# Performance work log

Measured on AMD Instinct MI355X. Metric: run time of the kernel, lower is better.

The kernel has to match this reference:

```python
import math
import jax, jax.numpy as jnp
from jax import lax

D_MODEL = 1024
BATCH = 8
SEQ = 4096
DEPTH = 2

GRID_W = 64
CTX_LEN = 256

RET_HEADS = 4
RET_DK = 128
RET_DV = 256
RET_CHUNK = 128
RET_QK = RET_HEADS * RET_DK
RET_V = RET_HEADS * RET_DV

GLA_HEADS = 4
GLA_DK = 128
GLA_DV = 256
GLA_RANK = 16
GLA_CHUNK = 64
GLA_LOGIT_NORM = 16.0
GLA_QK = GLA_HEADS * GLA_DK
GLA_V = GLA_HEADS * GLA_DV

ROPE_BASE = 10000.0
EPS = 1e-6

IN_SPLITS = (RET_QK, RET_QK, RET_V, RET_V, GLA_QK, GLA_QK, GLA_V, GLA_V, GLA_RANK, D_MODEL, D_MODEL)
IN_WIDTH = 2 * RET_QK + 2 * RET_V + 2 * GLA_QK + 2 * GLA_V + GLA_RANK + 2 * D_MODEL


def rms_norm(x, gain):
    xf = x.astype(jnp.float32)
    y = xf * lax.rsqrt(jnp.mean(xf * xf, axis=-1, keepdims=True) + EPS)
    return (y * gain.astype(jnp.float32)).astype(x.dtype)


def modulation(cvec, w_ada, b_ada):
    m = jax.nn.silu(cvec) @ w_ada + b_ada
    return jnp.split(m, 3, axis=-1)


def split_columns(p):
    idx, acc = [], 0
    for w in IN_SPLITS[:-1]:
        acc += w
        idx.append(acc)
    return jnp.split(p, idx, axis=-1)


def to_heads(t, n_heads):
    b, l, w = t.shape
    return t.reshape(b, l, n_heads, w // n_heads).transpose(0, 2, 1, 3)


def from_heads(t):
    b, h, l, d = t.shape
    return t.transpose(0, 2, 1, 3).reshape(b, l, h * d)


def flip(t):
    return jnp.flip(t, axis=2)


def axial_rotary(rows):
    r_idx, c_idx = jnp.meshgrid(jnp.arange(rows), jnp.arange(GRID_W), indexing="ij")
    r_idx = r_idx.reshape(-1).astype(jnp.float32)
    c_idx = c_idx.reshape(-1).astype(jnp.float32)
    n_freq = RET_DK // 4
    inv_freq = ROPE_BASE ** (-jnp.arange(n_freq, dtype=jnp.float32) / n_freq)
    ang_r = r_idx[:, None] * inv_freq
    ang_c = c_idx[:, None] * inv_freq
    ang = jnp.stack([ang_r, ang_r, ang_c, ang_c], axis=1).reshape(-1, RET_DK)
    return jnp.cos(ang), jnp.sin(ang)


def apply_rotary(t, cos, sin):
    tr = t.reshape(*t.shape[:-1], 2, 2, RET_DK // 4)
    rot = jnp.concatenate([-tr[..., 1:, :], tr[..., :1, :]], axis=-2).reshape(t.shape)
    return t * cos + rot * sin


def retention_chunked(q, k, v, log_gamma, state0, strict):
    b, nh, seq, dk = q.shape
    dv = v.shape[-1]
    n = seq // RET_CHUNK
    qc = q.reshape(b, nh, n, RET_CHUNK, dk)
    kc = k.reshape(b, nh, n, RET_CHUNK, dk)
    vc = v.reshape(b, nh, n, RET_CHUNK, dv)
    pos = jnp.arange(RET_CHUNK, dtype=jnp.float32)
    diff = pos[:, None] - pos[None, :]
    keep = (diff > 0) if strict else (diff >= 0)
    decay = jnp.where(keep, jnp.exp(log_gamma[:, None, None] * jnp.where(keep, diff, 0.0)), 0.0)
    scores = jnp.einsum("bhnid,bhnjd->bhnij", qc, kc) * decay[None, :, None]
    intra = jnp.einsum("bhnij,bhnje->bhnie", scores, vc)
    lgv = log_gamma[None, :, None, None, None]
    k_dec = kc * jnp.exp(lgv * (RET_CHUNK - 1.0 - pos)[:, None])
    kv_chunk = jnp.einsum("bhncd,bhnce->bhnde", k_dec, vc)
    gamma_chunk = jnp.exp(log_gamma * RET_CHUNK)[None, :, None, None]

    def step(s, kv):
        return gamma_chunk * s + kv, s

    s_final, s_prev = lax.scan(step, state0, jnp.moveaxis(kv_chunk, 2, 0))
    s_prev = jnp.moveaxis(s_prev, 0, 2)
    q_dec = qc * jnp.exp(lgv * (pos + 1.0)[:, None])
    inter = jnp.einsum("bhncd,bhnde->bhnce", q_dec, s_prev)
    return (intra + inter).reshape(b, nh, seq, dv), s_final


def gla_chunked(q, k, v, log_a, state0, strict):
    b, nh, seq, dk = q.shape
    dv = v.shape[-1]
    n = seq // GLA_CHUNK
    qc = q.reshape(b, nh, n, GLA_CHUNK, dk)
    kc = k.reshape(b, nh, n, GLA_CHUNK, dk)
    vc = v.reshape(b, nh, n, GLA_CHUNK, dv)
    g = jnp.cumsum(log_a.reshape(b, nh, n, GLA_CHUNK, dk), axis=3)
    g_ref = g[:, :, :, GLA_CHUNK // 2 - 1:GLA_CHUNK // 2, :]
    g_last = g[:, :, :, -1:, :]
    q_rel = qc * jnp.exp(g - g_ref)
    k_rel = kc * jnp.exp(g_ref - g)
    pos = jnp.arange(GLA_CHUNK)
    keep = (pos[:, None] > pos[None, :]) if strict else (pos[:, None] >= pos[None, :])
    scores = jnp.where(keep, jnp.einsum("bhnid,bhnjd->bhnij", q_rel, k_rel), 0.0)
    intra = jnp.einsum("bhnij,bhnje->bhnie", scores, vc)
    kv_chunk = jnp.einsum("bhncd,bhnce->bhnde", kc * jnp.exp(g_last - g), vc)
    chunk_decay = jnp.exp(g_last[:, :, :, 0, :])

    def step(s, inp):
        a, kv = inp
        return a[..., None] * s + kv, s

    s_final, s_prev = lax.scan(step, state0, (jnp.moveaxis(chunk_decay, 2, 0), jnp.moveaxis(kv_chunk, 2, 0)))
    s_prev = jnp.moveaxis(s_prev, 0, 2)
    inter = jnp.einsum("bhncd,bhnde->bhnce", qc * jnp.exp(g), s_prev)
    return (intra + inter).reshape(b, nh, seq, dv), s_final


def gla_log_decay(z, w_up, b_up):
    logit = (z @ w_up + b_up).astype(jnp.float32)
    return to_heads(jax.nn.log_sigmoid(logit) / GLA_LOGIT_NORM, GLA_HEADS)


def token_mixers(u, w_in, ret_decay, gla_w_up, gla_b_up, rotary, init_states):
    p = u @ w_in
    rq, rk, rv, rg, gq, gk, gv, gg, glr, ma, mb = split_columns(p)
    s_rf0, s_rb0, s_gf0, s_gb0 = init_states
    rq = to_heads(rq, RET_HEADS) * RET_DK ** -0.5
    rk = to_heads(rk, RET_HEADS)
    if rotary is not None:
        cos, sin = rotary
        rq = apply_rotary(rq, cos, sin)
        rk = apply_rotary(rk, cos, sin)
    rv = to_heads(rv, RET_HEADS)
    log_gamma = jnp.log1p(-jnp.exp(ret_decay.astype(jnp.float32)))
    ret_f, s_rf = retention_chunked(rq, rk, rv, log_gamma[0], s_rf0, False)
    ret_b, s_rb = retention_chunked(flip(rq), flip(rk), flip(rv), log_gamma[1], s_rb0, True)
    ret = ret_f + flip(ret_b)
    gq = to_heads(gq, GLA_HEADS) * GLA_DK ** -0.5
    gk = to_heads(gk, GLA_HEADS)
    gv = to_heads(gv, GLA_HEADS)
    log_a_f = gla_log_decay(glr, gla_w_up[0], gla_b_up[0])
    log_a_b = gla_log_decay(glr, gla_w_up[1], gla_b_up[1])
    gla_f, s_gf = gla_chunked(gq, gk, gv, log_a_f, s_gf0, False)
    gla_b, s_gb = gla_chunked(flip(gq), flip(gk), flip(gv), flip(log_a_b), s_gb0, True)
    gla = gla_f + flip(gla_b)
    return (ret, gla, rg, gg, ma, mb), (s_rf, s_rb, s_gf, s_gb)


def head_group_norm(o, gain):
    of = o.astype(jnp.float32)
    mu = jnp.mean(of, axis=-1, keepdims=True)
    var = jnp.mean(jnp.square(of - mu), axis=-1, keepdims=True)
    return from_heads((of - mu) * lax.rsqrt(var + EPS)) * gain.astype(jnp.float32)


def head_rms_norm(o, gain):
    of = o.astype(jnp.float32)
    y = of * lax.rsqrt(jnp.mean(of * of, axis=-1, keepdims=True) + EPS)
    return from_heads(y) * gain.astype(jnp.float32)


def merge_branches(parts, ret_norm_gain, gla_norm_gain, w_branch_ret, w_branch_gla, w_out):
    ret, gla, rg, gg, ma, mb = parts
    dtype = rg.dtype
    y_ret = (head_group_norm(ret, ret_norm_gain).astype(dtype) * jax.nn.silu(rg)) @ w_branch_ret
    y_gla = (head_rms_norm(gla, gla_norm_gain).astype(dtype) * jax.nn.silu(gg)) @ w_branch_gla
    merged = jax.nn.sigmoid(ma) * y_ret + jax.nn.sigmoid(mb) * y_gla
    return merged @ w_out


def setup_inputs(seed: int = 0) -> dict:
    key = jax.random.key(seed)
    ks = jax.random.split(key, 18)

    def normal(k, shape, scale):
        return scale * jax.random.normal(k, shape, jnp.float32)

    ret_decay_base = -math.log(2.0) * (5.0 + jnp.arange(RET_HEADS, dtype=jnp.float32))
    return {
        "x": normal(ks[0], (BATCH, SEQ, D_MODEL), 1.0),
        "c": normal(ks[1], (BATCH, D_MODEL), 1.0),
        "ctx": normal(ks[2], (BATCH, CTX_LEN, D_MODEL), 1.0),
        "c_ctx": normal(ks[3], (D_MODEL,), 1.0),
        "norm_gain": 1.0 + normal(ks[4], (DEPTH, D_MODEL), 0.1),
        "w_ada": normal(ks[5], (DEPTH, D_MODEL, 3 * D_MODEL), 0.5 * D_MODEL ** -0.5),
        "b_ada": normal(ks[6], (DEPTH, 3 * D_MODEL), 0.02),
        "w_in": normal(ks[7], (DEPTH, D_MODEL, IN_WIDTH), D_MODEL ** -0.5),
        "ret_decay": ret_decay_base + normal(ks[8], (DEPTH, 2, RET_HEADS), 0.05),
        "gla_w_up": normal(ks[9], (DEPTH, 2, GLA_RANK, GLA_QK), GLA_RANK ** -0.5),
        "gla_b_up": normal(ks[10], (DEPTH, 2, GLA_QK), 0.1),
        "ret_norm_gain": 1.0 + normal(ks[11], (DEPTH, RET_V), 0.1),
        "gla_norm_gain": 1.0 + normal(ks[12], (DEPTH, GLA_V), 0.1),
        "w_branch_ret": normal(ks[13], (DEPTH, RET_V, D_MODEL), RET_V ** -0.5),
        "w_branch_gla": normal(ks[14], (DEPTH, GLA_V, D_MODEL), GLA_V ** -0.5),
        "w_out": normal(ks[15], (DEPTH, D_MODEL, D_MODEL), D_MODEL ** -0.5),
        "final_norm_gain": 1.0 + normal(ks[16], (D_MODEL,), 0.1),
    }


def reference(x, c, ctx, c_ctx, norm_gain, w_ada, b_ada, w_in, ret_decay, gla_w_up, gla_b_up,
              ret_norm_gain, gla_norm_gain, w_branch_ret, w_branch_gla, w_out, final_norm_gain):
    batch, n_latent = x.shape[0], x.shape[1]
    rows = n_latent // GRID_W
    rotary = axial_rotary(rows)
    zero_states = (
        jnp.zeros((batch, RET_HEADS, RET_DK, RET_DV), jnp.float32),
        jnp.zeros((batch, RET_HEADS, RET_DK, RET_DV), jnp.float32),
        jnp.zeros((batch, GLA_HEADS, GLA_DK, GLA_DV), jnp.float32),
        jnp.zeros((batch, GLA_HEADS, GLA_DK, GLA_DV), jnp.float32),
    )
    h_lat, h_ctx = x, ctx
    for l in range(DEPTH):
        shift_x, scale_x, gate_x = modulation(c, w_ada[l], b_ada[l])
        shift_c, scale_c, gate_c = modulation(c_ctx, w_ada[l], b_ada[l])
        u_ctx = rms_norm(h_ctx, norm_gain[l]) * (1.0 + scale_c) + shift_c
        ctx_parts, ctx_states = token_mixers(u_ctx, w_in[l], ret_decay[l], gla_w_up[l], gla_b_up[l],
                                             None, zero_states)
        u_lat = rms_norm(h_lat, norm_gain[l]) * (1.0 + scale_x[:, None, :]) + shift_x[:, None, :]
        lat_parts, _ = token_mixers(u_lat, w_in[l], ret_decay[l], gla_w_up[l], gla_b_up[l],
                                    rotary, ctx_states)
        h_lat = h_lat + gate_x[:, None, :] * merge_branches(
            lat_parts, ret_norm_gain[l], gla_norm_gain[l], w_branch_ret[l], w_branch_gla[l], w_out[l])
        if l < DEPTH - 1:
            h_ctx = h_ctx + gate_c * merge_branches(
                ctx_parts, ret_norm_gain[l], gla_norm_gain[l], w_branch_ret[l], w_branch_gla[l], w_out[l])
    return rms_norm(h_lat, final_norm_gain)
```

## Files before the change

### kernel.hip

```cpp
#include <hip/hip_runtime.h>
#include <hip/hip_cooperative_groups.h>
#include <cstdio>
namespace cg = cooperative_groups;

typedef unsigned short u16;
using bf16x8 = __attribute__((ext_vector_type(8))) short;
using bf16x4 = __attribute__((ext_vector_type(4))) short;
using f32x4  = __attribute__((ext_vector_type(4))) float;

#define NTHREADS 512
#define DM 1024
#define NB 8
#define SEQL 4096
#define CTXL 256
#define MLAT 32768
#define MCTX 2048
#define MTOT 34816
#define INW 8208

#define OFF_S    0ull
#define OFF_RG   (OFF_S   + (size_t)MTOT * 4096 * 2)
#define OFF_U    (OFF_RG  + (size_t)MTOT * 2048 * 2)
#define OFF_WT   (OFF_U   + (size_t)MTOT * 1024 * 2)
#define WT_ROWS  11392
#define OFF_GLR  (OFF_WT  + (size_t)WT_ROWS * 1024 * 2)
#define OFF_HCTX (OFF_GLR + (size_t)MTOT * 16 * 4)
#define OFF_MOD  (OFF_HCTX+ (size_t)MCTX * 1024 * 4)
#define OFF_ROT  (OFF_MOD + (size_t)2 * 9 * 3072 * 4)
#define OFF_BAR  (OFF_ROT + (size_t)64 * 32 * 2 * 4)
#define OFF_END  (OFF_BAR + 16384)

#define WT_SCAN 0
#define WT_GATE 4224
#define WT_BRR  8320
#define WT_BRG  9344
#define WT_OUT  10368

#define XB_LDS_OFF 161792
#define LDS_BYTES 161808
#define SCAN_GB   80896

struct Params {
  const float* x; const float* c; const float* ctx; const float* c_ctx;
  const float* norm_gain; const float* w_ada; const float* b_ada; const float* w_in;
  const float* ret_decay; const float* gla_w_up; const float* gla_b_up;
  const float* ret_norm_gain; const float* gla_norm_gain;
  const float* w_br_ret; const float* w_br_gla; const float* w_out; const float* final_gain;
  float* out; char* ws;
};

__device__ __forceinline__ u16 f2bf(float f) {
  __bf16 h = (__bf16)f;
  return *(u16*)&h;
}
__device__ __forceinline__ float bf2f(u16 h) { return __uint_as_float(((unsigned)h) << 16); }
__device__ __forceinline__ float sigmoidf_(float x) { return __builtin_amdgcn_rcpf(1.f + __expf(-x)); }
__device__ __forceinline__ float siluf_(float x) { return x * __builtin_amdgcn_rcpf(1.f + __expf(-x)); }

__device__ __forceinline__ int opaque_tid() { int t = threadIdx.x; asm volatile("" : "+v"(t)); return t; }

__device__ __forceinline__ float wave_sum(float v, int lane) {
#pragma unroll
  for (int o = 32; o > 0; o >>= 1)
    v += __int_as_float(__builtin_amdgcn_ds_bpermute((lane ^ o) << 2, __float_as_int(v)));
  return v;
}

__device__ __forceinline__ const float* wt_src(const Params& p, int l, int n, int& ld) {
  if (n < WT_GATE) {
    int tile = n >> 7, cc = n & 127;
    int col;
    if (tile < 8) {
      int d = (cc & 64) | ((cc & 16) << 1) | ((cc & 32) >> 1) | (cc & 15);
      col = tile * 128 + d;
    } else if (tile < 16) col = 1024 + (tile - 8) * 128 + cc;
    else if (tile < 24) col = 3072 + (tile - 16) * 128 + cc;
    else if (tile < 32) col = 4096 + (tile - 24) * 128 + cc;
    else { if (cc >= 16) { ld = 0; return nullptr; } col = 6144 + cc; }
    ld = INW; return p.w_in + (size_t)l * DM * INW + col;
  } else if (n < WT_BRR) {
    int g = n - WT_GATE; int col;
    if (g < 1024) col = 2048 + g;
    else if (g < 2048) col = 5120 + (g - 1024);
    else if (g < 3072) col = 6160 + (g - 2048);
    else col = 7184 + (g - 3072);
    ld = INW; return p.w_in + (size_t)l * DM * INW + col;
  } else if (n < WT_BRG) { ld = DM; return p.w_br_ret + (size_t)l * DM * DM + (n - WT_BRR); }
  else if (n < WT_OUT)   { ld = DM; return p.w_br_gla + (size_t)l * DM * DM + (n - WT_BRG); }
  else                   { ld = DM; return p.w_out    + (size_t)l * DM * DM + (n - WT_OUT); }
}

#define WT_UNITS (178 * 4)
__device__ __forceinline__ void wt_unit(const Params& p, int l, int unit, char* smem) {
  float* tile = (float*)smem;
  int nb = unit >> 2, kg = unit & 3;
  int tid = opaque_tid();
  int n0 = nb * 64, kbase = kg * 256;
  float v[4][8];
  {
    int nl = tid & 63, kq = tid >> 6;
    int ld; const float* src = wt_src(p, l, n0 + nl, ld);
#pragma unroll
    for (int q = 0; q < 4; ++q)
#pragma unroll
      for (int i = 0; i < 8; ++i) v[q][i] = src ? src[(size_t)(kbase + q * 64 + kq + 8 * i) * ld] : 0.f;
  }
  u16* wt = (u16*)(p.ws + OFF_WT);
#pragma unroll
  for (int q = 0; q < 4; ++q) {
    __syncthreads();
    {
      int nl = tid & 63, kq = tid >> 6;
#pragma unroll
      for (int i = 0; i < 8; ++i) tile[(kq + 8 * i) * 65 + nl] = v[q][i];
    }
    __syncthreads();
    {
      int nl = tid >> 3, kq = tid & 7;
      bf16x8 o;
#pragma unroll
      for (int j = 0; j < 8; ++j) o[j] = (short)f2bf(tile[(kq * 8 + j) * 65 + nl]);
      *(bf16x8*)(wt + (size_t)(n0 + nl) * 1024 + kbase + q * 64 + kq * 8) = o;
    }
  }
  __syncthreads();
}

__device__ __forceinline__ void mod_unit(const Params& p, int unit, char* smem) {
  float* sc = (float*)smem;
  float* red = sc + 9 * 1024;
  int l = unit / 48, jb = unit % 48;
  int tid = opaque_tid();
  for (int i = tid; i < 9 * 1024; i += NTHREADS) {
    int r = i >> 10, k = i & 1023;
    float v = (r < 8) ? p.c[r * 1024 + k] : p.c_ctx[k];
    sc[i] = siluf_(v);
  }
  __syncthreads();
  int jl = tid & 63, kg = tid >> 6;
  int j = jb * 64 + jl;
  float acc[9];
#pragma unroll
  for (int r = 0; r < 9; ++r) acc[r] = 0.f;
  const float* w = p.w_ada + (size_t)l * DM * 3072 + j;
#pragma unroll 16
  for (int k = kg * 128; k < kg * 128 + 128; ++k) {
    float wv = w[(size_t)k * 3072];
#pragma unroll
    for (int r = 0; r < 9; ++r) acc[r] += sc[r * 1024 + k] * wv;
  }
#pragma unroll
  for (int r = 0; r < 9; ++r) red[(kg * 9 + r) * 64 + jl] = acc[r];
  __syncthreads();
  float* mod = (float*)(p.ws + OFF_MOD);
  for (int i = tid; i < 9 * 64; i += NTHREADS) {
    int r = i >> 6, jj = i & 63;
    float s = 0.f;
#pragma unroll
    for (int g = 0; g < 8; ++g) s += red[(g * 9 + r) * 64 + jj];
    mod[((size_t)l * 9 + r) * 3072 + jb * 64 + jj] = s + p.b_ada[l * 3072 + jb * 64 + jj];
  }
  __syncthreads();
}

__device__ __forceinline__ void rot_unit(const Params& p) {
  float* rot = (float*)(p.ws + OFF_ROT);
  for (int i = opaque_tid(); i < 64 * 32; i += NTHREADS) {
    int pos = i >> 5, f = i & 31;
    float inv = exp2f(-(float)f * (13.287712379549449f / 32.f));
    float ang = (float)pos * inv;
    rot[i * 2] = __cosf(ang);
    rot[i * 2 + 1] = __sinf(ang);
  }
}

__device__ __forceinline__ void phase_u(const Params& p, int l) {
  const int tid = opaque_tid(); int wave = tid >> 6, lane = tid & 63;
  const float* mod = (const float*)(p.ws + OFF_MOD) + (size_t)l * 9 * 3072;
  const float* gain = p.norm_gain + l * DM;
  u16* U = (u16*)(p.ws + OFF_U);
  for (int row = (blockIdx.x * 8 + wave) * 4; row < MTOT; row += gridDim.x * 32) {
    const float* h; int r;
    if (row < MLAT) { h = (l == 0 ? p.x : p.out) + (size_t)row * DM; r = row >> 12; }
    else { int cr = row - MLAT; h = (l == 0 ? p.ctx : (const float*)(p.ws + OFF_HCTX)) + (size_t)cr * DM; r = 8; }
    float4 v[4][4]; float ss[4];
#pragma unroll
    for (int q = 0; q < 4; ++q) {
      ss[q] = 0.f;
#pragma unroll
      for (int i = 0; i < 4; ++i) v[q][i] = *(const float4*)(h + q * DM + i * 256 + lane * 4);
    }
#pragma unroll
    for (int q = 0; q < 4; ++q) {
#pragma unroll
      for (int i = 0; i < 4; ++i) ss[q] += v[q][i].x * v[q][i].x + v[q][i].y * v[q][i].y + v[q][i].z * v[q][i].z + v[q][i].w * v[q][i].w;
      ss[q] = rsqrtf(wave_sum(ss[q], lane) * (1.f / 1024.f) + 1e-6f);
    }
    const float* sh = mod + r * 3072;
#pragma unroll
    for (int i = 0; i < 4; ++i) {
      int cidx = i * 256 + lane * 4;
      float4 g = *(const float4*)(gain + cidx);
      float4 s = *(const float4*)(sh + cidx);
      float4 sc = *(const float4*)(sh + 1024 + cidx);
      g.x *= (1.f + sc.x); g.y *= (1.f + sc.y); g.z *= (1.f + sc.z); g.w *= (1.f + sc.w);
#pragma unroll
      for (int q = 0; q < 4; ++q) {
        bf16x4 o;
        o[0] = (short)f2bf(v[q][i].x * ss[q] * g.x + s.x);
        o[1] = (short)f2bf(v[q][i].y * ss[q] * g.y + s.y);
        o[2] = (short)f2bf(v[q][i].z * ss[q] * g.z + s.z);
        o[3] = (short)f2bf(v[q][i].w * ss[q] * g.w + s.w);
        *(bf16x4*)(U + (size_t)(row + q) * DM + cidx) = o;
      }
    }
  }
}

__device__ __forceinline__ void phase_final(const Params& p) {
  const int tid = opaque_tid(); int wave = tid >> 6, lane = tid & 63;
  for (int row = (blockIdx.x * 8 + wave) * 4; row < MLAT; row += gridDim.x * 32) {
    float* h = p.out + (size_t)row * DM;
    float4 v[4][4]; float ss[4];
#pragma unroll
    for (int q = 0; q < 4; ++q) {
      ss[q] = 0.f;
#pragma unroll
      for (int i = 0; i < 4; ++i) v[q][i] = *(const float4*)(h + q * DM + i * 256 + lane * 4);
    }
#pragma unroll
    for (int q = 0; q < 4; ++q) {
#pragma unroll
      for (int i = 0; i < 4; ++i) ss[q] += v[q][i].x * v[q][i].x + v[q][i].y * v[q][i].y + v[q][i].z * v[q][i].z + v[q][i].w * v[q][i].w;
      ss[q] = rsqrtf(wave_sum(ss[q], lane) * (1.f / 1024.f) + 1e-6f);
    }
#pragma unroll
    for (int i = 0; i < 4; ++i) {
      int cidx = i * 256 + lane * 4;
      float4 g = *(const float4*)(p.final_gain + cidx);
#pragma unroll
      for (int q = 0; q < 4; ++q) {
        float4 o;
        o.x = v[q][i].x * ss[q] * g.x; o.y = v[q][i].y * ss[q] * g.y; o.z = v[q][i].z * ss[q] * g.z; o.w = v[q][i].w * ss[q] * g.w;
        *(float4*)(h + q * DM + cidx) = o;
      }
    }
  }
}

#define PG8_LAS __attribute__((address_space(3)))
typedef unsigned u32x4 __attribute__((ext_vector_type(4)));
namespace pg8 {
constexpr int BM = 256, BK = 64, HALF = 128, HTB = HALF * BK * 2, STAGE_BYTES = 8 * HTB, NXCD = 8, WGM = 8;
__device__ __forceinline__ int lds_byte(int r, int c) { const int st = (r >> 4) * 2 + (c >> 5), rr = r & 15, cc = c & 31, ob = rr * 64 + cc * 2; return st * 1024 + (ob ^ (((ob >> 9) & 1) << 5)); }
__device__ __forceinline__ void stage_rc(int b, int& R, int& C) { const int st = b / 1024, sb = b % 1024, swz = sb ^ (((sb >> 9) & 1) << 5); R = (st >> 1) * 16 + swz / 64; C = (st & 1) * 32 + (swz % 64) / 2; }
__device__ __forceinline__ int perm32(int rho) { const int n = rho >> 4, i = rho & 15; return 8 * (i >> 2) + 4 * n + (i & 3); }
struct Unit { int pm, pn; };
struct Gemm { const u16* A; const u16* Bt; int lda; int M, N, K; };
struct StaticOrder {
  int nM, nN, nwg, G, c;
  __device__ void init(int M, int N, int G_, int c_) { nM = M / BM; nN = N / BM; nwg = nM * nN; G = G_; c = c_; }
  __device__ bool next(int i, Unit& u) const {
    const long L = (long)i * G + c; if (L >= nwg) return false;
    int wgid = (int)L; { const int q = nwg / NXCD, r = nwg % NXCD, xcd = wgid % NXCD, off = wgid / NXCD; wgid = (xcd < r ? xcd * (q + 1) : r * (q + 1) + (xcd - r) * q) + off; }
    const int nig = WGM * nN, gid = wgid / nig, fm = gid * WGM, gsz = (nM - fm) < WGM ? (nM - fm) : WGM;
    u.pm = fm + ((wgid % nig) % gsz); u.pn = (wgid % nig) / gsz; return true;
  }
};
typedef __attribute__((ext_vector_type(2))) float cvt_f2_t;
typedef __attribute__((ext_vector_type(2))) __bf16 cvt_b2_t;
__device__ __forceinline__ unsigned cvt_pk_bf16(float lo, float hi) { cvt_f2_t f = {lo, hi}; cvt_b2_t r = __builtin_convertvector(f, cvt_b2_t); return __builtin_bit_cast(unsigned, r); }

template <class Epi>
__device__ __forceinline__ void gemm_phase(PG8_LAS unsigned char* lds, const Gemm g, const StaticOrder& S, const Epi& E, const int tid) {
  const int wid = __builtin_amdgcn_readfirstlane(tid >> 6), lane = tid & 63, wr = wid >> 2, wc = wid & 3, fr = lane & 15, fq = lane >> 4;
  const int K = g.K, nt = K / BK;
  unsigned voffA[2], voffB[2];
#pragma unroll
  for (int i = 0; i < 2; ++i) { int R, C; stage_rc(tid * 16 + i * 8192, R, C); const int Rb = Epi::PERM ? ((R & ~31) + perm32(R & 31)) : R;
    voffA[i] = (unsigned)(R * g.lda + C) * 2u; voffB[i] = (unsigned)(Rb * K + C) * 2u; }
  const size_t kstep = (size_t)(BK * 2);
// ... 121 lines not shown
#pragma unroll
          for (int m = 0; m < 4; ++m) {
            const unsigned rl = rl0 + ai * 128 + m * 16;
            const float4 c0 = cs[m][0], c1 = cs[m][1], c2 = cs[m][2], c3 = cs[m][3];
            const f32x4 v0 = acc[ai][bj][m][0], v1 = acc[ai][bj][m][1];
            f32x4 p0, p1;
#pragma unroll
            for (int j = 0; j < 4; ++j) { p0[j] = xlane32(v0[j], lane); p1[j] = xlane32(v1[j], lane); }
            f32x4 o0, o1;
            o0[0] = (v0[0] * c0.x + sgn * p0[0] * c0.y) * scl; o0[1] = (v0[1] * c0.z + sgn * p0[1] * c0.w) * scl;
            o0[2] = (v0[2] * c1.x + sgn * p0[2] * c1.y) * scl; o0[3] = (v0[3] * c1.z + sgn * p0[3] * c1.w) * scl;
            o1[0] = (v1[0] * c2.x + sgn * p1[0] * c2.y) * scl; o1[1] = (v1[1] * c2.z + sgn * p1[1] * c2.w) * scl;
            o1[2] = (v1[2] * c3.x + sgn * p1[2] * c3.y) * scl; o1[3] = (v1[3] * c3.z + sgn * p1[3] * c3.w) * scl;
            *(u32x4*)(Sb + rl * 4096u + cb) = pack8v(o0, o1);
            __builtin_amdgcn_sched_barrier(0);
          }
        }
      } else {
#pragma unroll
        for (int ai = 0; ai < 2; ++ai)
#pragma unroll
          for (int m = 0; m < 4; ++m) {
            const unsigned rl = rl0 + ai * 128 + m * 16;
            *(u32x4*)(Sb + rl * 4096u + cb) = pack8v(acc[ai][bj][m][0] * scl, acc[ai][bj][m][1] * scl);
            __builtin_amdgcn_sched_barrier(0);
          }
      }
    }
  }
};

struct EpiGate {
  static constexpr bool PERM = true;
  const u16* RG; const float* stats; u16* S; const float* rgain; const float* ggain;
  __device__ __forceinline__ void operator()(const f32x4 (&acc)[2][2][4][2], const pg8::Unit& u, int wr, int wc, int fr, int fq, int lane) const {
    u16* Sb = S + (size_t)u.pm * 256 * 4096;
    unsigned rl0 = wr * 64 + fr; asm volatile("" : "+v"(rl0));
    if (u.pn < 8) {
      const int branch = u.pn >> 2, head = u.pn & 3;
      const u16* RGb = RG + (size_t)u.pm * 256 * 2048 + branch * 1024;
      const float* stb = stats + (size_t)u.pm * 256 * 16 + (branch * 4 + head) * 2;
      const float* gain = branch ? ggain : rgain;
#pragma unroll
      for (int bj = 0; bj < 2; ++bj) {
        const unsigned cb = head * 256 + bj * 128 + wc * 32 + fq * 8;
        const float4 g0 = *(const float4*)(gain + cb), g1 = *(const float4*)(gain + cb + 4);
#pragma unroll
        for (int ai = 0; ai < 2; ++ai) {
        float2 stv[4]; bf16x8 xrv[4];
#pragma unroll
        for (int q = 0; q < 4; ++q) {
          const unsigned rl = rl0 + ai * 128 + q * 16;
          stv[q] = *(const float2*)(stb + rl * 16u);
          xrv[q] = *(const bf16x8*)(RGb + rl * 2048u + cb);
        }
        __builtin_amdgcn_sched_barrier(0);
#pragma unroll
          for (int m = 0; m < 4; ++m) {
            const unsigned rl = rl0 + ai * 128 + m * 16;
            const float2 st = stv[m];
            const bf16x8 xr = xrv[m];
            f32x4 v0 = acc[ai][bj][m][0], v1 = acc[ai][bj][m][1];
            asm volatile("" : "+v"(v0), "+v"(v1));
            f32x4 o0, o1;
            o0[0] = (bf2f((u16)xr[0]) * st.x + st.y) * g0.x * siluf_(v0[0]); o0[1] = (bf2f((u16)xr[1]) * st.x + st.y) * g0.y * siluf_(v0[1]);
            o0[2] = (bf2f((u16)xr[2]) * st.x + st.y) * g0.z * siluf_(v0[2]); o0[3] = (bf2f((u16)xr[3]) * st.x + st.y) * g0.w * siluf_(v0[3]);
            o1[0] = (bf2f((u16)xr[4]) * st.x + st.y) * g1.x * siluf_(v1[0]); o1[1] = (bf2f((u16)xr[5]) * st.x + st.y) * g1.y * siluf_(v1[1]);
            o1[2] = (bf2f((u16)xr[6]) * st.x + st.y) * g1.z * siluf_(v1[2]); o1[3] = (bf2f((u16)xr[7]) * st.x + st.y) * g1.w * siluf_(v1[3]);
            *(u32x4*)(Sb + rl * 4096u + 2048u + branch * 1024 + cb) = pack8v(o0, o1);
            __builtin_amdgcn_sched_barrier(0);
          }
        }
      }
    } else {
#pragma unroll
      for (int bj = 0; bj < 2; ++bj) {
        const unsigned cb = (u.pn - 8) * 256 + bj * 128 + wc * 32 + fq * 8;
#pragma unroll
        for (int ai = 0; ai < 2; ++ai)
#pragma unroll
          for (int m = 0; m < 4; ++m) {
            const unsigned rl = rl0 + ai * 128 + m * 16;
            f32x4 v0 = acc[ai][bj][m][0], v1 = acc[ai][bj][m][1];
            asm volatile("" : "+v"(v0), "+v"(v1));
            f32x4 o0, o1;
#pragma unroll
            for (int j = 0; j < 4; ++j) { o0[j] = sigmoidf_(v0[j]); o1[j] = sigmoidf_(v1[j]); }
            *(u32x4*)(Sb + rl * 4096u + cb) = pack8v(o0, o1);
            __builtin_amdgcn_sched_barrier(0);
          }
      }
    }
  }
};

struct EpiMerge {
  static constexpr bool PERM = true;
  const u16* S; u16* MG; int pass;
  __device__ __forceinline__ void operator()(const f32x4 (&acc)[2][2][4][2], const pg8::Unit& u, int wr, int wc, int fr, int fq, int lane) const {
    const u16* Sb = S + (size_t)u.pm * 256 * 4096 + pass * 1024;
    u16* MGb = MG + (size_t)u.pm * 256 * 1024;
    unsigned rl0 = wr * 64 + fr; asm volatile("" : "+v"(rl0));
#pragma unroll
    for (int bj = 0; bj < 2; ++bj) {
      const unsigned cb = u.pn * 256 + bj * 128 + wc * 32 + fq * 8;
#pragma unroll
      for (int ai = 0; ai < 2; ++ai) {
      bf16x8 gtv[4], oldv_[4];
#pragma unroll
      for (int q = 0; q < 4; ++q) {
        const unsigned rl = rl0 + ai * 128 + q * 16;
        gtv[q] = *(const bf16x8*)(Sb + rl * 4096u + cb);
        if (pass) oldv_[q] = *(const bf16x8*)(MGb + rl * 1024u + cb);
      }
      __builtin_amdgcn_sched_barrier(0);
#pragma unroll
        for (int m = 0; m < 4; ++m) {
          const unsigned rl = rl0 + ai * 128 + m * 16;
          const bf16x8 gt = gtv[m];
          f32x4 o0 = acc[ai][bj][m][0], o1 = acc[ai][bj][m][1];
#pragma unroll
          for (int j = 0; j < 4; ++j) { o0[j] *= bf2f((u16)gt[j]); o1[j] *= bf2f((u16)gt[4 + j]); }
          if (pass) {
            const bf16x8 old = oldv_[m];
#pragma unroll
            for (int j = 0; j < 4; ++j) { o0[j] += bf2f((u16)old[j]); o1[j] += bf2f((u16)old[4 + j]); }
          }
          *(u32x4*)(MGb + rl * 1024u + cb) = pack8v(o0, o1);
            __builtin_amdgcn_sched_barrier(0);
        }
      }
    }
  }
};

struct EpiOut {
  static constexpr bool PERM = false;
  const float* x_lat; const float* x_ctx; float* o_lat; float* o_ctx; const float* mod;
  __device__ __forceinline__ void operator()(const f32x4 (&acc)[2][2][4][2], const pg8::Unit& u, int wr, int wc, int fr, int fq, int lane) const {
    const float* hin; float* hout; int rmod;
    if (u.pm < 128) { hin = x_lat + (size_t)u.pm * 256 * DM; hout = o_lat + (size_t)u.pm * 256 * DM; rmod = u.pm >> 4; }
    else { hin = x_ctx + (size_t)(u.pm - 128) * 256 * DM; hout = o_ctx + (size_t)(u.pm - 128) * 256 * DM; rmod = 8; }
    const float* gate = mod + rmod * 3072 + 2048;
    unsigned rl0 = wr * 64 + fr; asm volatile("" : "+v"(rl0));
#pragma unroll
    for (int bj = 0; bj < 2; ++bj)
#pragma unroll
      for (int n = 0; n < 2; ++n) {
        const unsigned cb = u.pn * 256 + bj * 128 + wc * 32 + n * 16 + fq * 4;
        const float4 g = *(const float4*)(gate + cb);
        float4 hv[8];
#pragma unroll
        for (int q = 0; q < 8; ++q) hv[q] = *(const float4*)(hin + (rl0 + (q >> 2) * 128 + (q & 3) * 16) * 1024u + cb);
        __builtin_amdgcn_sched_barrier(0);
#pragma unroll
        for (int ai = 0; ai < 2; ++ai)
#pragma unroll
          for (int m = 0; m < 4; ++m) {
            const unsigned o = (rl0 + ai * 128 + m * 16) * 1024u + cb;
            const float4 h = hv[ai * 4 + m];
            const f32x4 v = acc[ai][bj][m][n];
            *(float4*)(hout + o) = make_float4(h.x + g.x * v[0], h.y + g.y * v[1], h.z + g.z * v[2], h.w + g.w * v[3]);
          }
      }
  }
};

__device__ __forceinline__ void phase_stats(const Params& p, int l) {
  const int tid = opaque_tid(); const int wave = tid >> 6, lane = tid & 63;
  const u16* RG = (const u16*)(p.ws + OFF_RG);
  float* ST = (float*)(p.ws + OFF_STATS);
  const int nrows = (l == 0) ? MTOT : MLAT;
  for (int row = (blockIdx.x * 8 + wave) * 4; row < nrows; row += gridDim.x * 32) {
    bf16x8 v[4][4];
#pragma unroll
    for (int q = 0; q < 4; ++q)
#pragma unroll
      for (int i = 0; i < 4; ++i) v[q][i] = *(const bf16x8*)(RG + (size_t)(row + q) * 2048 + i * 512 + lane * 8);
#pragma unroll
    for (int q = 0; q < 4; ++q)
#pragma unroll
      for (int i = 0; i < 4; ++i) {
        float s1 = 0.f, s2 = 0.f;
#pragma unroll
        for (int x = 0; x < 8; ++x) { float a = bf2f((u16)v[q][i][x]); s1 += a; s2 += a * a; }
#pragma unroll
        for (int o = 16; o > 0; o >>= 1) {
          s1 += __int_as_float(__builtin_amdgcn_ds_bpermute((lane ^ o) << 2, __float_as_int(s1)));
          s2 += __int_as_float(__builtin_amdgcn_ds_bpermute((lane ^ o) << 2, __float_as_int(s2)));
        }
        float sa, sb;
        if ((i >> 1) == 0) { float mu = s1 * (1.f / 256.f); float var = fmaxf(s2 * (1.f / 256.f) - mu * mu, 0.f); sa = rsqrtf(var + 1e-6f); sb = -mu * sa; }
        else { sa = rsqrtf(s2 * (1.f / 256.f) + 1e-6f); sb = 0.f; }
        if ((lane & 31) == 0) *(float2*)(ST + ((size_t)(row + q) * 8 + (i >> 1) * 4 + 2 * (i & 1) + (lane >> 5)) * 2) = make_float2(sa, sb);
      }
  }
}

#define OFF_VECS OFF_WT
__device__ __forceinline__ float logsig16(float x) { return (fminf(x, 0.f) - __logf(1.f + __expf(-fabsf(x)))) * (1.f / 16.f); }

typedef __attribute__((ext_vector_type(2))) float f32x2_t;

template <int SW>
__device__ __forceinline__ void prepass_sweep4(const float* GLRS, const f32x2_t (&w2)[4][16], const f32x2_t (&b2)[4], u16* Sq, u16* Ub,
                                               float (&accF)[4], float (&accB)[4]) {
#pragma unroll
  for (int c = 0; c < 4; ++c) { accF[c] = 0.f; accB[c] = 0.f; }
#pragma unroll 4
  for (int u = 0; u < 32; ++u) {
    const int i = SW ? 32 + u : 31 - u;
    const bf16x4 q4 = *(const bf16x4*)(Sq + (unsigned)i * 4096u);
    const bf16x4 k4 = *(const bf16x4*)(Sq + (unsigned)i * 4096u + 512u);
    const float4* gr = (const float4*)(GLRS + (i & 31) * 16);
    const float4 g0 = gr[0], g1 = gr[1], g2 = gr[2], g3 = gr[3];
    bf16x4 oqf, okf, oqb, okb;
#pragma unroll
    for (int c = 0; c < 4; ++c) {
      f32x2_t x = b2[c];
      x = w2[c][0] * g0.x + x;  x = w2[c][1] * g0.y + x;  x = w2[c][2] * g0.z + x;  x = w2[c][3] * g0.w + x;
      x = w2[c][4] * g1.x + x;  x = w2[c][5] * g1.y + x;  x = w2[c][6] * g1.z + x;  x = w2[c][7] * g1.w + x;
      x = w2[c][8] * g2.x + x;  x = w2[c][9] * g2.y + x;  x = w2[c][10] * g2.z + x; x = w2[c][11] * g2.w + x;
      x = w2[c][12] * g3.x + x; x = w2[c][13] * g3.y + x; x = w2[c][14] * g3.z + x; x = w2[c][15] * g3.w + x;
      const float laf = logsig16(x.x), lab = logsig16(x.y);
      float relf, relb;
      if (SW == 0) { relf = -accF[c]; accF[c] += laf; accB[c] += lab; relb = accB[c]; }
      else         { accF[c] += laf; relf = accF[c]; relb = -accB[c]; accB[c] += lab; }
      const float q = bf2f((u16)q4[c]), k = bf2f((u16)k4[c]);
      oqf[c] = (short)f2bf(q * __expf(relf)); okf[c] = (short)f2bf(k * __expf(-relf));
      oqb[c] = (short)f2bf(q * __expf(relb)); okb[c] = (short)f2bf(k * __expf(-relb));
    }
    *(bf16x4*)(Sq + (unsigned)i * 4096u) = oqf;
    *(bf16x4*)(Sq + (unsigned)i * 4096u + 512u) = okf;
    *(bf16x4*)(Ub + (unsigned)i * 1024u) = oqb;
    *(bf16x4*)(Ub + (unsigned)i * 1024u + 512u) = okb;
  }
}

__device__ __forceinline__ void gla_prepass_unit(const Params& p, int l, int bunit, char* smem) {
  const int tid = opaque_tid();
  const int ul = __builtin_amdgcn_readfirstlane(tid >> 7);
  const int gu = bunit * 4 + ul;
  const int sw = gu & 1, ch = gu >> 1;
  const int b = ch / 68, cid = ch % 68;
  const int base = cid < 4 ? (MLAT + b * 256 + cid * 64) : (b * 4096 + (cid - 4) * 64);
  float* GLRS = (float*)smem + ul * 512;
  const int col0 = (tid & 127) * 4;
  __syncthreads();
  {
    const int uw = (tid >> 6) & 1, lane = tid & 63, fr = lane & 15, fq = lane >> 4;
    f32x4 g = (f32x4){0.f, 0.f, 0.f, 0.f};
    const u16* Ua = (const u16*)(p.ws + OFF_U) + (size_t)(base + sw * 32 + uw * 16 + fr) * 1024 + fq * 8;
    const u16* Wb = (const u16*)(p.ws + OFF_WT) + (size_t)(4096 + fr) * 1024 + fq * 8;
#pragma unroll 16
    for (int k = 0; k < 1024; k += 32) {
      bf16x8 a = *(const bf16x8*)(Ua + k);
      bf16x8 w = *(const bf16x8*)(Wb + k);
      g = __builtin_amdgcn_mfma_f32_16x16x32_bf16(a, w, g, 0, 0, 0);
    }
#pragma unroll
    for (int j = 0; j < 4; ++j) GLRS[(uw * 16 + fq * 4 + j) * 16 + fr] = g[j];
  }
  f32x2_t w2[4][16], b2[4];
  {
    const float* w0 = p.gla_w_up + (size_t)(l * 2 + 0) * 16 * 512 + col0;
    const float* w1 = p.gla_w_up + (size_t)(l * 2 + 1) * 16 * 512 + col0;
// ... 131 lines not shown
__device__ __forceinline__ bf16x8 scale8(bf16x8 v, float f) {
  bf16x8 o;
#pragma unroll
  for (int x = 0; x < 8; ++x) o[x] = (short)f2bf(bf2f((u16)v[x]) * f);
  return o;
}

__device__ __forceinline__ void lds_barrier() { asm volatile("s_waitcnt lgkmcnt(0)" ::: "memory"); __builtin_amdgcn_s_barrier(); asm volatile("" ::: "memory"); }

template <int branch>
__device__ __forceinline__ void scan_item(const Params& p, int l, int item, char* smem) {
  const int b = (item >> 4) & 7, h = (item >> 2) & 3, slice = item & 3;
  const int tid = opaque_tid(), wid = __builtin_amdgcn_readfirstlane(tid >> 6), lane = tid & 63;
  const int dir = wid >> 2, gw = wid & 3, gt = tid & 255;
  const int fr = lane & 15, fq = lane >> 4;
  char* G = smem + dir * SCAN_GB;
  const unsigned Ga = (unsigned)(size_t)G;
  const u16* S = (const u16*)(p.ws + OFF_S);
  u16* RG = (u16*)(p.ws + OFF_RG);
  const u16* qsrc; unsigned qstride;
  if (branch == 0) { qsrc = S + h * 128; qstride = 4096; }
  else if (dir == 0) { qsrc = S + 2048 + h * 128; qstride = 4096; }
  else { qsrc = (l == 0 ? (const u16*)p.out : (const u16*)(p.ws + OFF_U)) + h * 128; qstride = 1024; }
  const int voff = branch * 2048 + 1024 + h * 256 + slice * 64;
  const int ooff = branch * 1024 + h * 256 + slice * 64;
  float lg = 0.f, egc = 1.f;
  if (branch == 0) { lg = __logf(1.f - __expf(p.ret_decay[(l * 2 + dir) * 4 + h])); egc = __expf(32.f * lg); }
  const float* VECS = (const float*)(p.ws + OFF_VECS) + ((size_t)(dir * 544 + b * 68) * 2) * 512 + h * 128;
  f32x4 st[2][4];
#pragma unroll
  for (int m = 0; m < 2; ++m)
#pragma unroll
    for (int n = 0; n < 4; ++n) st[m][n] = (f32x4){0.f, 0.f, 0.f, 0.f};

  const int qj = gt >> 4, qc = gt & 15;
  const int vj = gt >> 3, vc = gt & 7;
  bf16x8 pq[4], pk[4], pv[2];
  float4 peg[2], pel[2];
  auto prefetch = [&](int s) {
    int base, cid;
    if (s < 4) { int cc = dir ? 3 - s : s; base = MLAT + b * 256 + cc * 64; cid = cc; }
    else { int c = s - 4; int cc = dir ? 63 - c : c; base = b * 4096 + cc * 64; cid = 4 + cc; }
#pragma unroll
    for (int i = 0; i < 4; ++i) {
      int jp = qj + 16 * i;
      const u16* qb_ = qsrc + (size_t)base * qstride;
      unsigned ro = (unsigned)(dir ? 63 - jp : jp) * qstride + qc * 8;
      pq[i] = *(const bf16x8*)(qb_ + ro);
      pk[i] = *(const bf16x8*)(qb_ + ro + 512);
    }
#pragma unroll
    for (int i = 0; i < 2; ++i) {
      int jp = vj + 32 * i;
      pv[i] = *(const bf16x8*)((S + (size_t)base * 4096 + voff) + ((unsigned)(dir ? 63 - jp : jp) * 4096u + vc * 8));
    }
    (void)cid;
  };
  auto prefetch_vecs = [&](int s) {
    if (branch == 1) {
      int cid;
      if (s < 4) { cid = dir ? 3 - s : s; } else { int c = s - 4; cid = 4 + (dir ? 63 - c : c); }
#pragma unroll
      for (int m = 0; m < 2; ++m) {
        int d0 = gw * 32 + m * 16 + fq * 4;
        peg[m] = *(const float4*)(VECS + (size_t)cid * 1024 + d0);
        pel[m] = *(const float4*)(VECS + (size_t)cid * 1024 + 512 + d0);
      }
    } else {
#pragma unroll
      for (int m = 0; m < 2; ++m) { peg[m] = make_float4(egc, egc, egc, egc); pel[m] = peg[m]; }
    }
  };
  prefetch(0);
  prefetch_vecs(0);
  __syncthreads();

  for (int s = 0; s < 68; ++s) {
    int base; bool first; bool wout;
    if (s < 4) { int cc = dir ? 3 - s : s; base = MLAT + b * 256 + cc * 64; first = s < 2; wout = (l == 0); }
    else { int c = s - 4; int cc = dir ? 63 - c : c; base = b * 4096 + cc * 64; first = c < 32; wout = true; }
    float4 (&eg)[2] = peg; float4 (&el)[2] = pel;
#pragma unroll
    for (int i = 0; i < 4; ++i) {
      int jp = qj + 16 * i;
      bf16x8 qv = pq[i], kv_ = pk[i];
      if (branch == 0) {
        float fqs = __expf((float)(jp - 31) * lg), fks = __expf((float)(31 - jp) * lg);
        qv = scale8(qv, fqs); kv_ = scale8(kv_, fks);
      }
      *(bf16x8*)(G + L_QR + off128(jp, qc * 8)) = qv;
      *(bf16x8*)(G + L_KR + off128(jp, qc * 8)) = kv_;
    }
#pragma unroll
    for (int i = 0; i < 2; ++i) *(bf16x8*)(G + L_V + off64(vj + 32 * i, vc * 8)) = pv[i];
#pragma unroll
    for (int m = 0; m < 2; ++m) {
      int d0 = gw * 32 + m * 16 + fq * 4;
#pragma unroll
      for (int n = 0; n < 4; ++n) {
        int e = n * 16 + fr;
        bf16x4 o4;
        o4[0] = (short)f2bf(st[m][n][0] * eg[m].x); o4[1] = (short)f2bf(st[m][n][1] * eg[m].y);
        o4[2] = (short)f2bf(st[m][n][2] * eg[m].z); o4[3] = (short)f2bf(st[m][n][3] * eg[m].w);
        *(bf16x4*)(G + L_SGT + off128(e, d0)) = o4;
      }
    }
    u16 oldv[4][4];
    u16* dstb = RG + (size_t)base * 2048 + ooff;
    if (wout && !first) {
#pragma unroll
      for (int r = 0; r < 4; ++r) {
        int ip = gw * 16 + fq * 4 + r;
        unsigned ro = (unsigned)(dir ? 63 - ip : ip) * 2048u + fr;
#pragma unroll
        for (int n = 0; n < 4; ++n) oldv[r][n] = dstb[ro + n * 16];
      }
    }
    if (s + 1 < 68) prefetch(s + 1);
    lds_barrier();
    f32x4 pt[4], o[4];
#pragma unroll
    for (int n = 0; n < 4; ++n) { pt[n] = (f32x4){0.f, 0.f, 0.f, 0.f}; o[n] = (f32x4){0.f, 0.f, 0.f, 0.f}; }
#pragma unroll
    for (int ks = 0; ks < 4; ++ks) {
      int kc = ks * 32 + fq * 8;
      bf16x8 qa = *(const bf16x8*)(G + L_QR + off128(gw * 16 + fr, kc));
#pragma unroll
      for (int n = 0; n < 4; ++n) {
        bf16x8 ka = *(const bf16x8*)(G + L_KR + off128(n * 16 + fr, kc));
        bf16x8 sb = *(const bf16x8*)(G + L_SGT + off128(n * 16 + fr, kc));
        pt[n] = __builtin_amdgcn_mfma_f32_16x16x32_bf16(ka, qa, pt[n], 0, 0, 0);
        o[n] = __builtin_amdgcn_mfma_f32_16x16x32_bf16(qa, sb, o[n], 0, 0, 0);
      }
    }
    {
      const int ip = gw * 16 + fr;
#pragma unroll
      for (int n = 0; n < 4; ++n) {
        const int j0 = n * 16 + fq * 4;
        bf16x4 w;
#pragma unroll
        for (int r = 0; r < 4; ++r) {
          int jp = j0 + r;
          bool keep = dir ? (ip > jp) : (ip >= jp);
          w[r] = (short)f2bf(keep ? pt[n][r] : 0.f);
        }
        *(bf16x4*)(G + L_P + off64(ip, j0)) = w;
      }
    }
    asm volatile("s_waitcnt lgkmcnt(0)" ::: "memory");
    {
      const int tg = lane >> 4, tq = (lane & 15) >> 2, tp = lane & 3;
#pragma unroll
      for (int m = 0; m < 2; ++m) {
        f32x4 kv[4];
#pragma unroll
        for (int n = 0; n < 4; ++n) kv[n] = (f32x4){0.f, 0.f, 0.f, 0.f};
#pragma unroll
        for (int ks = 0; ks < 2; ++ks) {
          int kc = ks * 32 + fq * 8;
          const char* kp = G + L_KR + (8 * tg + tq) * 272 + (gw * 32 + 4 * tp) * 2 + ks * 32 * 272 + m * 32;
          const char* vp = G + L_V + (8 * tg + tq) * 144 + (4 * tp) * 2 + ks * 32 * 144;
          const bf16x8 km = tr_pair(kp, 4 * 272);
          bf16x8 vb[4];
#pragma unroll
          for (int n = 0; n < 4; ++n) vb[n] = tr_pair(vp + n * 32, 4 * 144);
          bf16x8 pa;
          if (m == 0) pa = *(const bf16x8*)(G + L_P + off64(gw * 16 + fr, kc));
#pragma unroll
          for (int n = 0; n < 4; ++n) {
            if (m == 0) o[n] = __builtin_amdgcn_mfma_f32_16x16x32_bf16(pa, vb[n], o[n], 0, 0, 0);
            kv[n] = __builtin_amdgcn_mfma_f32_16x16x32_bf16(km, vb[n], kv[n], 0, 0, 0);
          }
        }
#pragma unroll
        for (int n = 0; n < 4; ++n) {
          st[m][n][0] = eg[m].x * el[m].x * st[m][n][0] + el[m].x * kv[n][0];
          st[m][n][1] = eg[m].y * el[m].y * st[m][n][1] + el[m].y * kv[n][1];
          st[m][n][2] = eg[m].z * el[m].z * st[m][n][2] + el[m].z * kv[n][2];
          st[m][n][3] = eg[m].w * el[m].w * st[m][n][3] + el[m].w * kv[n][3];
        }
      }
    }
    if (branch == 1 && s + 1 < 68) prefetch_vecs(s + 1);
    if (wout) {
#pragma unroll
      for (int r = 0; r < 4; ++r) {
        int ip = gw * 16 + fq * 4 + r;
        unsigned ro = (unsigned)(dir ? 63 - ip : ip) * 2048u + fr;
#pragma unroll
        for (int n = 0; n < 4; ++n) {
          float v = o[n][r];
          if (!first) v += bf2f(oldv[r][n]);
          dstb[ro + n * 16] = f2bf(v);
        }
      }
    }
    __syncthreads();
  }
}

#define NPHASE 18
__device__ __forceinline__ void run_phase(const Params& p, int ph, char* smem) {
  const int nblk = gridDim.x, bid = blockIdx.x;
  if (ph == 0) {
#ifdef REP_P0
    for (int rep = 0; rep < REP_P0; ++rep)
#endif
    for (int u = bid; u < WT_UNITS + 96 + 1; u += nblk) {
      if (u < 96) mod_unit(p, u, smem);
      else if (u == 96) rot_unit(p);
      else wt_unit(p, 0, u - 97, smem);
    }
    return;
  }
  if (ph == NPHASE - 1) { phase_final(p); return; }
  const int l = (ph - 1) / 8, sp = (ph - 1) % 8;
  PG8_LAS unsigned char* lds = (PG8_LAS unsigned char*)smem;
  switch (sp) {
    case 0:
      phase_u(p, l);
      if (l == 1) for (int u = bid; u < WT_UNITS; u += nblk) wt_unit(p, 1, u, smem);
      break;
    case 1: {
      pg8::Gemm g{(const u16*)(p.ws + OFF_U), (const u16*)(p.ws + OFF_WT) + (size_t)WT_SCAN * 1024, 1024, MTOT, 4096, 1024};
      pg8::StaticOrder S; S.init(g.M, g.N, nblk, bid);
      EpiScanIn E{(u16*)(p.ws + OFF_S), (const float*)(p.ws + OFF_ROT)};
      pg8::gemm_phase(lds, g, S, E, opaque_tid());
    } break;
    case 2:
      for (int t = bid; t < 256; t += nblk) gla_prepass_unit(p, l, t, smem);
      for (int t = 1024 + (bid + 96) % nblk; t < 1088; t += nblk) gla_prepass_unit1(p, l, t, smem);
      break;
    case 3:
#ifdef REP_SCAN
      for (int rep = 0; rep < REP_SCAN; ++rep)
#endif
      for (int t = bid; t < 256; t += nblk) { if (t < 128) scan_item<0>(p, l, t, smem); else scan_item<1>(p, l, t, smem); } break;
    case 4:
      if (l != 0) phase_u(p, l);
      phase_stats(p, l);
      break;
    case 5: {
      pg8::Gemm g{(const u16*)(p.ws + OFF_U), (const u16*)(p.ws + OFF_WT) + (size_t)WT_GATE * 1024, 1024, l == 0 ? MTOT : MLAT, 4096, 1024};
      pg8::StaticOrder S; S.init(g.M, g.N, nblk, bid);
      EpiGate E{(const u16*)(p.ws + OFF_RG), (const float*)(p.ws + OFF_STATS), (u16*)(p.ws + OFF_S), p.ret_norm_gain + l * 1024, p.gla_norm_gain + l * 1024};
      pg8::gemm_phase(lds, g, S, E, opaque_tid());
    } break;
    case 6: {
#pragma unroll 1
      for (int pass = 0; pass < 2; ++pass) {
        pg8::Gemm g{(const u16*)(p.ws + OFF_S) + 2048 + pass * 1024, (const u16*)(p.ws + OFF_WT) + (size_t)(WT_BRR + pass * 1024) * 1024, 4096, l == 0 ? MTOT : MLAT, 1024, 1024};
        pg8::StaticOrder S; S.init(g.M, g.N, nblk, bid);
        EpiMerge E{(const u16*)(p.ws + OFF_S), (u16*)(p.ws + OFF_U), pass};
        pg8::gemm_phase(lds, g, S, E, opaque_tid());
      }
    } break;
    case 7: {
      pg8::Gemm g{(const u16*)(p.ws + OFF_U), (const u16*)(p.ws + OFF_WT) + (size_t)WT_OUT * 1024, 1024, l == 0 ? MTOT : MLAT, 1024, 1024};
      pg8::StaticOrder S; S.init(g.M, g.N, nblk, bid);
      EpiOut E{l == 0 ? p.x : p.out, p.ctx, p.out, (float*)(p.ws + OFF_HCTX), (const float*)(p.ws + OFF_MOD) + (size_t)l * 9 * 3072};
      pg8::gemm_phase(lds, g, S, E, opaque_tid());
    } break;
  }
}

#define XB_TMO      128
#define XB_XCNT(j)  (256  + 64 * (j))
#define XB_XSUB(j)  (1280 + 64 * (j))
#define XB_XGEN(j)  (2304 + 64 * (j))
#define XB_TOP      3328
#define XB_TOPGEN   3392
#define XCD_BAR_WORDS 3456
#define XB_SPIN_CAP (1u << 18)
__device__ __forceinline__ unsigned xb_ld(unsigned* p)              { return __hip_atomic_load(p, __ATOMIC_RELAXED, __HIP_MEMORY_SCOPE_AGENT); }
__device__ __forceinline__ unsigned xb_add(unsigned* p, unsigned v) { return __hip_atomic_fetch_add(p, v, __ATOMIC_RELAXED, __HIP_MEMORY_SCOPE_AGENT); }
__device__ __forceinline__ unsigned xb_xcc_id() { return (unsigned)__builtin_amdgcn_s_getreg((3 << 11) | 20) & 0xFu; }
#define XB_SPIN(cond, bar) do { unsigned _sp = 0; while (cond) { __builtin_amdgcn_s_sleep(1); \
    if ((++_sp & 255u) == 0u) { if (xb_ld(&(bar)[XB_TMO])) break; if (_sp > XB_SPIN_CAP) { atomicAdd(&(bar)[XB_TMO], 1u); break; } } } } while (0)

__device__ __forceinline__ void xcd_barrier_complete(unsigned* bar, unsigned x, unsigned& nloc, unsigned& nx) {
  const unsigned G = gridDim.x * gridDim.y * gridDim.z;
  unsigned sum, cnt, mine, sp = 0u;
  for (;;) {
    sum = 0u; cnt = 0u; mine = 0u;
#pragma unroll
    for (unsigned j = 0; j < 16; ++j) { const unsigned c = xb_ld(&bar[XB_XCNT(j)]); sum += c; cnt += (c > 0u) ? 1u : 0u; mine = (j == x) ? c : mine; }
    if (sum == G) break;
    __builtin_amdgcn_s_sleep(1);
    if ((++sp & 255u) == 0u) { if (xb_ld(&bar[XB_TMO])) break; if (sp > XB_SPIN_CAP) { atomicAdd(&bar[XB_TMO], 1u); break; } }
  }
// ... 82 lines not shown
```

Before: 3.170 ms.

## Use nontemporal loads for streamed data, split scan prefetch, remap scan blocks

Swaps many plain global loads of streamed activations and weights (weight transpose, adaLN, RMSNorm rows, gate/merge epilogues, scan inputs) for nontemporal loads, so single-use data is less likely to evict reused lines from cache. In the scan, the decay-vector prefetch is split so the eg vector is fetched earlier than el, and the eg*el product is computed once per chunk instead of inside the inner loop. The scan work items are also permuted across blocks, likely to improve cache or XCD locality. Nontemporal hints can hurt if some of that data was in fact reused from cache.

```diff
diff --git a/kernel.hip b/kernel.hip
--- a/kernel.hip
+++ b/kernel.hip
@@ -56,6 +56,9 @@
 __device__ __forceinline__ float bf2f(u16 h) { return __uint_as_float(((unsigned)h) << 16); }
 __device__ __forceinline__ float sigmoidf_(float x) { return __builtin_amdgcn_rcpf(1.f + __expf(-x)); }
 __device__ __forceinline__ float siluf_(float x) { return x * __builtin_amdgcn_rcpf(1.f + __expf(-x)); }
+
+__device__ __forceinline__ float4 ldnt4(const float* p) { f32x4 t = __builtin_nontemporal_load((const f32x4*)p); return make_float4(t[0], t[1], t[2], t[3]); }
+__device__ __forceinline__ bf16x8 ldnt8(const u16* p) { return __builtin_nontemporal_load((const bf16x8*)p); }
 
 __device__ __forceinline__ int opaque_tid() { int t = threadIdx.x; asm volatile("" : "+v"(t)); return t; }
 
@@ -103,7 +106,7 @@
 #pragma unroll
     for (int q = 0; q < 4; ++q)
 #pragma unroll
-      for (int i = 0; i < 8; ++i) v[q][i] = src ? src[(size_t)(kbase + q * 64 + kq + 8 * i) * ld] : 0.f;
+      for (int i = 0; i < 8; ++i) v[q][i] = src ? __builtin_nontemporal_load(src + (size_t)(kbase + q * 64 + kq + 8 * i) * ld) : 0.f;
   }
   u16* wt = (u16*)(p.ws + OFF_WT);
 #pragma unroll
@@ -145,7 +148,7 @@
   const float* w = p.w_ada + (size_t)l * DM * 3072 + j;
 #pragma unroll 16
   for (int k = kg * 128; k < kg * 128 + 128; ++k) {
-    float wv = w[(size_t)k * 3072];
+    float wv = __builtin_nontemporal_load(w + (size_t)k * 3072);
 #pragma unroll
     for (int r = 0; r < 9; ++r) acc[r] += sc[r * 1024 + k] * wv;
   }
@@ -188,7 +191,7 @@
     for (int q = 0; q < 4; ++q) {
       ss[q] = 0.f;
 #pragma unroll
-      for (int i = 0; i < 4; ++i) v[q][i] = *(const float4*)(h + q * DM + i * 256 + lane * 4);
+      for (int i = 0; i < 4; ++i) v[q][i] = ldnt4(h + q * DM + i * 256 + lane * 4);
     }
 #pragma unroll
     for (int q = 0; q < 4; ++q) {
@@ -226,7 +229,7 @@
     for (int q = 0; q < 4; ++q) {
       ss[q] = 0.f;
 #pragma unroll
-      for (int i = 0; i < 4; ++i) v[q][i] = *(const float4*)(h + q * DM + i * 256 + lane * 4);
+      for (int i = 0; i < 4; ++i) v[q][i] = ldnt4(h + q * DM + i * 256 + lane * 4);
     }
 #pragma unroll
     for (int q = 0; q < 4; ++q) {
@@ -454,7 +457,7 @@
         for (int q = 0; q < 4; ++q) {
           const unsigned rl = rl0 + ai * 128 + q * 16;
           stv[q] = *(const float2*)(stb + rl * 16u);
-          xrv[q] = *(const bf16x8*)(RGb + rl * 2048u + cb);
+          xrv[q] = ldnt8(RGb + rl * 2048u + cb);
         }
         __builtin_amdgcn_sched_barrier(0);
 #pragma unroll
@@ -512,8 +515,8 @@
 #pragma unroll
       for (int q = 0; q < 4; ++q) {
         const unsigned rl = rl0 + ai * 128 + q * 16;
-        gtv[q] = *(const bf16x8*)(Sb + rl * 4096u + cb);
-        if (pass) oldv_[q] = *(const bf16x8*)(MGb + rl * 1024u + cb);
+        gtv[q] = ldnt8(Sb + rl * 4096u + cb);
+        if (pass) oldv_[q] = ldnt8(MGb + rl * 1024u + cb);
       }
       __builtin_amdgcn_sched_barrier(0);
 #pragma unroll
@@ -553,7 +556,7 @@
         const float4 g = *(const float4*)(gate + cb);
         float4 hv[8];
 #pragma unroll
-        for (int q = 0; q < 8; ++q) hv[q] = *(const float4*)(hin + (rl0 + (q >> 2) * 128 + (q & 3) * 16) * 1024u + cb);
+        for (int q = 0; q < 8; ++q) hv[q] = ldnt4(hin + (rl0 + (q >> 2) * 128 + (q & 3) * 16) * 1024u + cb);
         __builtin_amdgcn_sched_barrier(0);
 #pragma unroll
         for (int ai = 0; ai < 2; ++ai)
@@ -578,7 +581,7 @@
 #pragma unroll
     for (int q = 0; q < 4; ++q)
 #pragma unroll
-      for (int i = 0; i < 4; ++i) v[q][i] = *(const bf16x8*)(RG + (size_t)(row + q) * 2048 + i * 512 + lane * 8);
+      for (int i = 0; i < 4; ++i) v[q][i] = ldnt8(RG + (size_t)(row + q) * 2048 + i * 512 + lane * 8);
 #pragma unroll
     for (int q = 0; q < 4; ++q)
 #pragma unroll
@@ -612,8 +615,8 @@
 #pragma unroll 4
   for (int u = 0; u < 32; ++u) {
     const int i = SW ? 32 + u : 31 - u;
-    const bf16x4 q4 = *(const bf16x4*)(Sq + (unsigned)i * 4096u);
-    const bf16x4 k4 = *(const bf16x4*)(Sq + (unsigned)i * 4096u + 512u);
+    const bf16x4 q4 = __builtin_nontemporal_load((const bf16x4*)(Sq + (unsigned)i * 4096u));
+    const bf16x4 k4 = __builtin_nontemporal_load((const bf16x4*)(Sq + (unsigned)i * 4096u + 512u));
     const float4* gr = (const float4*)(GLRS + (i & 31) * 16);
     const float4 g0 = gr[0], g1 = gr[1], g2 = gr[2], g3 = gr[3];
     bf16x4 oqf, okf, oqb, okb;
@@ -851,27 +854,34 @@
 #pragma unroll
     for (int i = 0; i < 2; ++i) {
       int jp = vj + 32 * i;
-      pv[i] = *(const bf16x8*)((S + (size_t)base * 4096 + voff) + ((unsigned)(dir ? 63 - jp : jp) * 4096u + vc * 8));
+      pv[i] = ldnt8((S + (size_t)base * 4096 + voff) + ((unsigned)(dir ? 63 - jp : jp) * 4096u + vc * 8));
     }
     (void)cid;
   };
-  auto prefetch_vecs = [&](int s) {
+  auto chunk_id = [&](int s) { int cid; if (s < 4) { cid = dir ? 3 - s : s; } else { int c = s - 4; cid = 4 + (dir ? 63 - c : c); } return cid; };
+  auto prefetch_eg = [&](int s) {
     if (branch == 1) {
-      int cid;
-      if (s < 4) { cid = dir ? 3 - s : s; } else { int c = s - 4; cid = 4 + (dir ? 63 - c : c); }
-#pragma unroll
-      for (int m = 0; m < 2; ++m) {
-        int d0 = gw * 32 + m * 16 + fq * 4;
-        peg[m] = *(const float4*)(VECS + (size_t)cid * 1024 + d0);
-        pel[m] = *(const float4*)(VECS + (size_t)cid * 1024 + 512 + d0);
-      }
+      const int cid = chunk_id(s);
+#pragma unroll
+      for (int m = 0; m < 2; ++m) peg[m] = *(const float4*)(VECS + (size_t)cid * 1024 + gw * 32 + m * 16 + fq * 4);
     } else {
 #pragma unroll
-      for (int m = 0; m < 2; ++m) { peg[m] = make_float4(egc, egc, egc, egc); pel[m] = peg[m]; }
+      for (int m = 0; m < 2; ++m) peg[m] = make_float4(egc, egc, egc, egc);
+    }
+  };
+  auto prefetch_el = [&](int s) {
+    if (branch == 1) {
+      const int cid = chunk_id(s);
+#pragma unroll
+      for (int m = 0; m < 2; ++m) pel[m] = *(const float4*)(VECS + (size_t)cid * 1024 + 512 + gw * 32 + m * 16 + fq * 4);
+    } else {
+#pragma unroll
+      for (int m = 0; m < 2; ++m) pel[m] = make_float4(egc, egc, egc, egc);
     }
   };
   prefetch(0);
-  prefetch_vecs(0);
+  prefetch_eg(0);
+  prefetch_el(0);
   __syncthreads();
 
   for (int s = 0; s < 68; ++s) {
@@ -879,6 +889,7 @@
     if (s < 4) { int cc = dir ? 3 - s : s; base = MLAT + b * 256 + cc * 64; first = s < 2; wout = (l == 0); }
     else { int c = s - 4; int cc = dir ? 63 - c : c; base = b * 4096 + cc * 64; first = c < 32; wout = true; }
     float4 (&eg)[2] = peg; float4 (&el)[2] = pel;
+    float4 egel[2];
 #pragma unroll
     for (int i = 0; i < 4; ++i) {
       int jp = qj + 16 * i;
@@ -904,6 +915,9 @@
         *(bf16x4*)(G + L_SGT + off128(e, d0)) = o4;
       }
     }
+#pragma unroll
+    for (int m = 0; m < 2; ++m) egel[m] = make_float4(eg[m].x * el[m].x, eg[m].y * el[m].y, eg[m].z * el[m].z, eg[m].w * el[m].w);
+    if (branch == 1 && s + 1 < 68) prefetch_eg(s + 1);
     u16 oldv[4][4];
     u16* dstb = RG + (size_t)base * 2048 + ooff;
     if (wout && !first) {
@@ -974,14 +988,14 @@
         }
 #pragma unroll
         for (int n = 0; n < 4; ++n) {
-          st[m][n][0] = eg[m].x * el[m].x * st[m][n][0] + el[m].x * kv[n][0];
-          st[m][n][1] = eg[m].y * el[m].y * st[m][n][1] + el[m].y * kv[n][1];
-          st[m][n][2] = eg[m].z * el[m].z * st[m][n][2] + el[m].z * kv[n][2];
-          st[m][n][3] = eg[m].w * el[m].w * st[m][n][3] + el[m].w * kv[n][3];
+          st[m][n][0] = egel[m].x * st[m][n][0] + el[m].x * kv[n][0];
+          st[m][n][1] = egel[m].y * st[m][n][1] + el[m].y * kv[n][1];
+          st[m][n][2] = egel[m].z * st[m][n][2] + el[m].z * kv[n][2];
+          st[m][n][3] = egel[m].w * st[m][n][3] + el[m].w * kv[n][3];
         }
       }
     }
-    if (branch == 1 && s + 1 < 68) prefetch_vecs(s + 1);
+    if (branch == 1 && s + 1 < 68) prefetch_el(s + 1);
     if (wout) {
 #pragma unroll
       for (int r = 0; r < 4; ++r) {
@@ -1035,7 +1049,13 @@
 #ifdef REP_SCAN
       for (int rep = 0; rep < REP_SCAN; ++rep)
 #endif
-      for (int t = bid; t < 256; t += nblk) { if (t < 128) scan_item<0>(p, l, t, smem); else scan_item<1>(p, l, t, smem); } break;
+      for (int t0 = bid; t0 < 256; t0 += nblk) {
+        const int x = t0 & 7, j = t0 >> 3;
+        const int grp = ((j >> 2) & 1) * 32 + x * 4 + (j >> 3);
+        const int t = (grp << 2) | (j & 3);
+        if (t < 128) scan_item<0>(p, l, t, smem); else scan_item<1>(p, l, t, smem);
+      }
+      break;
     case 4:
       if (l != 0) phase_u(p, l);
       phase_stats(p, l);
```

New measurement: 3.129 ms. No clear change (-1.3%).
